# Kernel optimization log

Hardware: AMD Instinct MI355X
Metric: run time of the kernel (lower is better)

## Reference

```python
import jax, jax.numpy as jnp
from jax import lax

D_MODEL = 1024
BATCH = 16
SEQ = 256
DEPTH = 4
DEC_BATCH = 4
DEC_SEQ = 4096
PAST_LEN = 512

GRID_W = 64
D_MIX = D_MODEL
N_DIR = 2
RW_HEADS = 4
RW_HEAD = 64
RW_W = RW_HEADS * RW_HEAD
RW_DECAY_RANK = 64
RW_A_RANK = 64
RW_GATE_RANK = 128
RW_GN_EPS = 64e-5
RW_IN = 3 * RW_W + N_DIR * RW_DECAY_RANK + N_DIR * RW_A_RANK + RW_GATE_RANK
MLA_HEADS = 8
MLA_NOPE = 64
MLA_ROPE = 32
MLA_V = 64
MLA_Q_RANK = 256
MLA_KV_RANK = 128
MLA_SCALE = (MLA_NOPE + MLA_ROPE) ** -0.5
ROPE_BASE = 10000.0
ROPE_AXIS_PAIRS = MLA_ROPE // 4
Q_BLOCK = 128
GM_GROUPS = 4
GM_GROUP_W = 64
GM_W = GM_GROUPS * GM_GROUP_W
CHUNK = 128
N_IN = RW_IN + MLA_Q_RANK + MLA_KV_RANK + MLA_ROPE + 2 * GM_W
D_FF = -(-8 * D_MODEL // (3 * 256)) * 256
ALPHA = (2 * DEPTH) ** 0.25
BETA = (8 * DEPTH) ** -0.25
F32 = jnp.float32


def _layer_norm(x, g, b, eps=1e-5):
    xf = x.astype(F32)
    mu = jnp.mean(xf, -1, keepdims=True)
    var = jnp.mean(jnp.square(xf - mu), -1, keepdims=True)
    return ((xf - mu) * lax.rsqrt(var + eps) * g + b).astype(x.dtype)


def _rms_norm(x, g, eps=1e-6):
    xf = x.astype(F32)
    return (xf * lax.rsqrt(jnp.mean(xf * xf, -1, keepdims=True) + eps) * g).astype(x.dtype)


def _axial_rope_tables(n_tok):
    rows = n_tok // GRID_W
    rr, cc = jnp.meshgrid(jnp.arange(rows), jnp.arange(GRID_W), indexing='ij')
    rr = rr.reshape(-1).astype(F32)
    cc = cc.reshape(-1).astype(F32)
    inv = ROPE_BASE ** (-jnp.arange(ROPE_AXIS_PAIRS, dtype=F32) / ROPE_AXIS_PAIRS)
    ang = jnp.concatenate([rr[:, None] * inv, cc[:, None] * inv], -1)
    return jnp.cos(ang), jnp.sin(ang)


def _apply_rope(x, cos, sin):
    half = x.shape[-1] // 2
    x1 = x[..., :half].astype(F32)
    x2 = x[..., half:].astype(F32)
    return jnp.concatenate([x1 * cos - x2 * sin, x1 * sin + x2 * cos], -1).astype(x.dtype)


def _centred_conv3(z, w):
    zp = jnp.pad(z, ((0, 0), (1, 1), (0, 0)))
    return zp[:, :-2] * w[0] + zp[:, 1:-1] * w[1] + zp[:, 2:] * w[2]


def _adaln(cond, w, b):
    return jnp.einsum('bd,de->be', jax.nn.silu(cond), w) + b


def _split_proj(h, w_in, rw_conv):
    z = jnp.einsum('btd,dn->btn', h, w_in)
    z_rw = _centred_conv3(z[..., :RW_IN], rw_conv)
    o = RW_IN
    zq = z[..., o:o + MLA_Q_RANK]
    o += MLA_Q_RANK
    zkv = z[..., o:o + MLA_KV_RANK]
    o += MLA_KV_RANK
    zkr = z[..., o:o + MLA_ROPE]
    o += MLA_ROPE
    zu = z[..., o:o + GM_W]
    zv = z[..., o + GM_W:o + 2 * GM_W]
    return z_rw, zq, zkv, zkr, zu, zv


def _rwkv7_bidir(z, s0, p):
    B, T, _ = z.shape
    H, N = RW_HEADS, RW_HEAD
    r = z[..., :RW_W]
    k = z[..., RW_W:2 * RW_W]
    v = z[..., 2 * RW_W:3 * RW_W]
    o = 3 * RW_W
    xw = z[..., o:o + N_DIR * RW_DECAY_RANK].reshape(B, T, N_DIR, RW_DECAY_RANK)
    o += N_DIR * RW_DECAY_RANK
    xa = z[..., o:o + N_DIR * RW_A_RANK].reshape(B, T, N_DIR, RW_A_RANK)
    o += N_DIR * RW_A_RANK
    xg = z[..., o:o + RW_GATE_RANK]
    w_log = -jax.nn.softplus(-(p['rw_w0'] + jnp.einsum('btdr,drc->btdc', jnp.tanh(xw), p['rw_w2']))) - 0.5
    decay = jnp.exp(-jnp.exp(w_log.astype(F32)))
    a = jax.nn.sigmoid(p['rw_a0'] + jnp.einsum('btdr,drc->btdc', xa, p['rw_a2']))
    g = jnp.einsum('btr,rc->btc', jax.nn.sigmoid(xg), p['rw_g2'])
    kk = (k * p['rw_kk']).reshape(B, T, H, N).astype(F32)
    kk = kk * lax.rsqrt(jnp.maximum(jnp.sum(kk * kk, -1, keepdims=True), 1e-24))
    k_d = k[:, :, None, :] * (1 + (a - 1) * p['rw_ka'])

    def per_dir(t):
        return jnp.moveaxis(t.reshape(B, T, N_DIR, H, N).astype(F32), 2, 0)

    def shared(t):
        return jnp.broadcast_to(t.reshape(B, T, H, N).astype(F32), (N_DIR, B, T, H, N))

    def time_major(t):
        return jnp.moveaxis(jnp.stack([t[0], t[1][:, ::-1]]), 2, 0)

    xs = tuple(time_major(t) for t in (shared(r), per_dir(decay), per_dir(k_d), shared(v), shared(kk), per_dir(a)))

    def step(S, inp):
        r_t, w_t, k_t, v_t, kk_t, a_t = inp
        s_kk = jnp.einsum('dbhvk,dbhk->dbhv', S, -kk_t)
        S = S * w_t[..., None, :] + s_kk[..., :, None] * (kk_t * a_t)[..., None, :] + v_t[..., :, None] * k_t[..., None, :]
        return S, jnp.einsum('dbhvk,dbhk->dbhv', S, r_t)

    s_fin, out = lax.scan(step, s0.astype(F32), xs)
    out = jnp.moveaxis(out, 0, 2)
    y = out[0] + out[1][:, ::-1]
    mu = jnp.mean(y, -1, keepdims=True)
    var = jnp.mean(jnp.square(y - mu), -1, keepdims=True)
    y = ((y - mu) * lax.rsqrt(var + RW_GN_EPS)).reshape(B, T, RW_W) * p['rw_gn_g'] + p['rw_gn_b']
    rk = jnp.sum(r.reshape(B, T, 1, H, N) * k_d.reshape(B, T, N_DIR, H, N) * p['rw_rk'], axis=(2, 4))[..., None]
    bonus = (rk * v.reshape(B, T, H, N)).reshape(B, T, RW_W).astype(F32)
    return ((y + bonus) * g).astype(z.dtype), s_fin


def _mla_qk(zq, zkv, zkr, p):
    B, T, _ = zq.shape
    q = jnp.einsum('btr,rn->btn', _rms_norm(zq, p['mla_q_norm']), p['mla_q_up'])
    q = q.reshape(B, T, MLA_HEADS, MLA_NOPE + MLA_ROPE)
    ckv = _rms_norm(zkv, p['mla_kv_norm'])
    return q[..., :MLA_NOPE], q[..., MLA_NOPE:], ckv, zkr


def _mla_expand(ckv, kv_up):
    B, T, _ = ckv.shape
    kv = jnp.einsum('btr,rn->btn', ckv, kv_up).reshape(B, T, MLA_HEADS, MLA_NOPE + MLA_V)
    return kv[..., :MLA_NOPE], kv[..., MLA_NOPE:]


def _mla_attend(q_nope, q_rope, k_nope, k_rope, v):
    B, Tq, H, _ = q_nope.shape
    nb = Tq // Q_BLOCK
    qn = jnp.swapaxes(q_nope.reshape(B, nb, Q_BLOCK, H, MLA_NOPE), 0, 1)
    qr = jnp.swapaxes(q_rope.reshape(B, nb, Q_BLOCK, H, MLA_ROPE), 0, 1)

    def block(args):
        qn_i, qr_i = args
        s = jnp.einsum('bqhd,bkhd->bhqk', qn_i, k_nope) + jnp.einsum('bqhr,bkr->bhqk', qr_i, k_rope)
        prob = jax.nn.softmax(s.astype(F32) * MLA_SCALE, axis=-1).astype(v.dtype)
        return jnp.einsum('bhqk,bkhd->bqhd', prob, v)

    o = lax.map(block, (qn, qr))
    return jnp.swapaxes(o, 0, 1).reshape(B, Tq, H * MLA_V)


def _chunk_mlp(zu, zv, p):
    B, T, _ = zu.shape
    u = jax.nn.gelu(zu)
    vf = jax.nn.gelu(zv).reshape(B, T, GM_GROUPS, GM_GROUP_W).astype(F32)
    mu = jnp.mean(vf, -1, keepdims=True)
    var = jnp.mean(jnp.square(vf - mu), -1, keepdims=True)
    vn = ((vf - mu) * lax.rsqrt(var + 1e-5)).reshape(B, T, GM_W) * p['gm_norm_g'] + p['gm_norm_b']
    vc = vn.astype(zu.dtype).reshape(B, T // CHUNK, CHUNK, GM_GROUPS, GM_GROUP_W)
    s = jnp.einsum('gpq,bnqgc->bnpgc', p['gm_ws'], vc) + p['gm_bs'].T[:, :, None]
    return u * s.reshape(B, T, GM_W)


def _swiglu(h, w_in, w_out):
    gu = jnp.einsum('btd,df->btf', h, w_in)
    return jnp.einsum('btf,fd->btd', jax.nn.silu(gu[..., :D_FF]) * gu[..., D_FF:], w_out)


def _trunk_layer(x, mod, p, s0, rope, ctx):
    shift1, scale1, gate1, shift2, scale2, gate2 = jnp.split(mod[:, None, :], 6, axis=-1)
    h = x * (1 + scale1) + shift1
    z_rw, zq, zkv, zkr, zu, zv = _split_proj(h, p['w_in'], p['rw_conv'])
    y_rw, s_fin = _rwkv7_bidir(z_rw, s0, p)
    q_nope, q_rope, ckv, krope = _mla_qk(zq, zkv, zkr, p)
    k_nope, v = _mla_expand(ckv, p['mla_kv_up'])
    k_rope = krope
    if rope is not None:
        cos, sin = rope
        q_rope = _apply_rope(q_rope, cos[:, None, :], sin[:, None, :])
        k_rope = _apply_rope(krope, cos, sin)
    if ctx is not None:
        ckv_c, krope_c = ctx
        k_nope_c, v_c = _mla_expand(ckv_c, p['mla_kv_up'])
        k_nope = jnp.concatenate([k_nope, k_nope_c], 1)
        k_rope = jnp.concatenate([k_rope, krope_c], 1)
        v = jnp.concatenate([v, v_c], 1)
    y_mla = _mla_attend(q_nope, q_rope, k_nope, k_rope, v)
    y_gm = _chunk_mlp(zu, zv, p)
    mix = jnp.einsum('btm,md->btd', jnp.concatenate([y_rw, y_mla, y_gm], -1), p['w_out'])
    x = _layer_norm(ALPHA * x + gate1 * mix, p['ln1_g'], p['ln1_b'])
    ff = _swiglu(x * (1 + scale2) + shift2, p['ffn_w_in'], p['ffn_w_out'])
    x = _layer_norm(ALPHA * x + gate2 * ff, p['ln2_g'], p['ln2_b'])
    return x, ckv, krope, s_fin


def setup_inputs(seed: int = 0) -> dict:
    key = jax.random.key(seed)
    ks = iter(jax.random.split(key, 48))
    L = DEPTH

    def nrm(shape, std):
        return std * jax.random.normal(next(ks), shape, F32)

    def gain(shape):
        return 1.0 + nrm(shape, 0.05)

    return {
        'x_prompt': nrm((BATCH, SEQ, D_MODEL), 1.0),
        'x_sample': nrm((DEC_BATCH, DEC_SEQ, D_MODEL), 1.0),
        'cache_ckv': nrm((DEC_BATCH, L, PAST_LEN, MLA_KV_RANK), 1.0),
        'cache_krope': nrm((DEC_BATCH, L, PAST_LEN, MLA_ROPE), 1.0),
        'state_rwkv': nrm((DEC_BATCH, L, N_DIR, RW_HEADS, RW_HEAD, RW_HEAD), 0.5),
        'c': nrm((DEC_BATCH, D_MODEL), 1.0),
        'c_ctx': nrm((D_MODEL,), 1.0),
        'ada_w': nrm((L, D_MODEL, 6 * D_MODEL), 0.5 * D_MODEL ** -0.5),
        'ada_b': nrm((L, 6 * D_MODEL), 0.02),
        'w_in': nrm((L, D_MODEL, N_IN), D_MODEL ** -0.5),
        'rw_conv': jnp.array([0.25, 0.5, 0.25], F32)[None, :, None] + nrm((L, 3, RW_IN), 0.05),
        'rw_w0': jax.random.uniform(next(ks), (L, N_DIR, RW_W), F32, -6.0, -1.0),
        'rw_w2': nrm((L, N_DIR, RW_DECAY_RANK, RW_W), 0.1 * RW_DECAY_RANK ** -0.5),
        'rw_a0': nrm((L, N_DIR, RW_W), 0.1),
        'rw_a2': nrm((L, N_DIR, RW_A_RANK, RW_W), 0.1 * RW_A_RANK ** -0.5),
        'rw_g2': nrm((L, RW_GATE_RANK, RW_W), RW_GATE_RANK ** -0.5),
        'rw_kk': 0.85 + nrm((L, RW_W), 0.05),
        'rw_ka': gain((L, RW_W)),
# ... rest of the reference not shown
```

## Files before the change

### kernel.hip

```cpp
#include <hip/hip_runtime.h>
#include <hip/hip_cooperative_groups.h>
#include <cstdint>
#include <cstdio>
namespace cg = cooperative_groups;

typedef unsigned short bf16_t;
typedef short bf16x8 __attribute__((ext_vector_type(8)));
typedef float f32x4 __attribute__((ext_vector_type(4)));
typedef float f32x2 __attribute__((ext_vector_type(2)));
typedef float f32x16 __attribute__((ext_vector_type(16)));
typedef unsigned u32x4 __attribute__((ext_vector_type(4)));
typedef unsigned u32x2 __attribute__((ext_vector_type(2)));

#define M_ALL 20480
#define M_CTX 4096
#define DM 1024
#define NIN 2080
#define DFF 2816
#define ALPHA_F 1.6817928305074290f
#define QSCALE (0.10206207261596575f * 1.4426950408889634f)
#define LAS __attribute__((address_space(3)))
#ifndef DUP_P2
#define DUP_P2 1
#endif
// ... 65 lines not shown

__device__ __forceinline__ P getP(kargp_t& kp) {
    asm volatile("" : "+s"(kp));
    typedef const float* const __attribute__((address_space(4)))* inp_t;
    inp_t in = (inp_t)kp;
    P p;
    p.x_prompt = in[0]; p.x_sample = in[1]; p.cache_ckv = in[2]; p.cache_krope = in[3]; p.state_rwkv = in[4]; p.c = in[5]; p.c_ctx = in[6];
    p.ada_w = in[7]; p.ada_b = in[8]; p.w_in = in[9]; p.rw_conv = in[10]; p.rw_w0 = in[11]; p.rw_w2 = in[12]; p.rw_a0 = in[13]; p.rw_a2 = in[14];
    p.rw_g2 = in[15]; p.rw_kk = in[16]; p.rw_ka = in[17]; p.rw_rk = in[18]; p.rw_gn_g = in[19]; p.rw_gn_b = in[20]; p.q_norm = in[21]; p.q_up = in[22];
    p.kv_norm = in[23]; p.kv_up = in[24]; p.gm_g = in[25]; p.gm_b = in[26]; p.gm_ws = in[27]; p.gm_bs = in[28]; p.w_out = in[29]; p.ln1_g = in[30];
    p.ln1_b = in[31]; p.ffn_in = in[32]; p.ffn_out = in[33]; p.ln2_g = in[34]; p.ln2_b = in[35];
    p.out = (float*)in[36]; char* ws = (char*)in[37];
    p.bar = (unsigned*)(ws + OFF_BAR); p.ctr = (int*)(ws + OFF_CTR); p.mod = (float*)(ws + OFF_MOD); p.ropeC = (float*)(ws + OFF_ROPEC); p.ropeS = (float*)(ws + OFF_ROPES);
    p.CkvB = (bf16_t*)(ws + OFF_CKVB); p.WtIn = (bf16_t*)(ws + OFF_WTIN); p.WtQ = (bf16_t*)(ws + OFF_WTQ); p.WtKVn = (bf16_t*)(ws + OFF_WTKVN); p.WtKV = (bf16_t*)(ws + OFF_WTKV);
    p.WtOut = (bf16_t*)(ws + OFF_WTOUT); p.WtF1 = (bf16_t*)(ws + OFF_WTF1); p.WtF2 = (bf16_t*)(ws + OFF_WTF2); p.WsB = (bf16_t*)(ws + OFF_WSB); p.W2t = (bf16_t*)(ws + OFF_W2T);
    p.A2t = (bf16_t*)(ws + OFF_A2T); p.G2t = (bf16_t*)(ws + OFF_G2T); p.Z = (bf16_t*)(ws + OFF_Z); p.RKV = (bf16_t*)(ws + OFF_RKV); p.Ee = (bf16_t*)(ws + OFF_EE); p.Aa = (bf16_t*)(ws + OFF_AA);
    p.Gg = (bf16_t*)(ws + OFF_GG); p.Qb = (bf16_t*)(ws + OFF_QB); p.Kb = (bf16_t*)(ws + OFF_KB); p.Kc = (bf16_t*)(ws + OFF_KC); p.Vt = (bf16_t*)(ws + OFF_VT); p.Vtc = (bf16_t*)(ws + OFF_VTC);
    p.hbmix = (bf16_t*)(ws + OFF_HBMIX); p.hidden = (bf16_t*)(ws + OFF_HIDDEN); p.ydir = (float*)(ws + OFF_YDIR);
    return p;
}

__device__ __forceinline__ float bf2f(bf16_t b) { return __uint_as_float(((unsigned)b) << 16); }
__device__ __forceinline__ unsigned pack2(float lo, float hi) { unsigned r; asm("v_cvt_pk_bf16_f32 %0, %1, %2" : "=v"(r) : "v"(lo), "v"(hi)); return r; }
__device__ __forceinline__ bf16_t f2bf(float f) { return (bf16_t)(pack2(f, 0.f) & 0xffffu); }
__device__ __forceinline__ float lo_bf(unsigned w) { return __uint_as_float(w << 16); }
__device__ __forceinline__ float hi_bf(unsigned w) { return __uint_as_float(w & 0xffff0000u); }
__device__ __forceinline__ float sigmoidf_(float x) { return __builtin_amdgcn_rcpf(1.0f + __builtin_amdgcn_exp2f(-1.4426950408889634f * x)); }
__device__ __forceinline__ float tanhf_(float x) { float e = __builtin_amdgcn_exp2f(2.8853900817779268f * x); return 1.0f - 2.0f * __builtin_amdgcn_rcpf(e + 1.0f); }
__device__ __forceinline__ float geluf_(float x) { return 0.5f * x * (1.0f + tanhf_(0.7978845608028654f * (x + 0.044715f * x * x * x))); }
template <int CTRL> __device__ __forceinline__ float dpp_add(float x) {
    int y = __builtin_amdgcn_update_dpp(0, __float_as_int(x), CTRL, 0xf, 0xf, false);
    return x + __int_as_float(y);
}
__device__ __forceinline__ float red4(float x) { x = dpp_add<0xB1>(x); x = dpp_add<0x4E>(x); return x; }
__device__ __forceinline__ float red8(float x) { x = red4(x); x = dpp_add<0x141>(x); return x; }
__device__ __forceinline__ float red16(float x) { x = red8(x); x = dpp_add<0x140>(x); return x; }
__device__ __forceinline__ int opaque_tid() { int t = threadIdx.x; asm volatile("" : "+v"(t)); return t; }
__device__ __forceinline__ int modrow_of(int row) { return row < M_CTX ? 0 : 1 + ((row - M_CTX) >> 12); }

#define XB_TMO 128
#define XB_XCNT(j) (256 + 64 * (j))
#define XB_XSUB(j) (1280 + 64 * (j))
#define XB_XGEN(j) (2304 + 64 * (j))
#define XB_TOP 3328
#define XB_TOPGEN 3392
#define XCD_BAR_WORDS 3456
#define XB_SPIN_CAP (1u << 22)
__device__ __forceinline__ unsigned xb_ld(unsigned* p) { return __hip_atomic_load(p, __ATOMIC_RELAXED, __HIP_MEMORY_SCOPE_AGENT); }
__device__ __forceinline__ unsigned xb_add(unsigned* p, unsigned v) { return __hip_atomic_fetch_add(p, v, __ATOMIC_RELAXED, __HIP_MEMORY_SCOPE_AGENT); }
__device__ __forceinline__ unsigned xb_xcc_id() { return (unsigned)__builtin_amdgcn_s_getreg((3 << 11) | 20) & 0xFu; }
#define XB_SPIN(cond, bar) do { unsigned _sp = 0; while (cond) { __builtin_amdgcn_s_sleep(1); \
    if ((++_sp & 255u) == 0u) { if (xb_ld(&(bar)[XB_TMO])) break; if (_sp > XB_SPIN_CAP) { atomicAdd(&(bar)[XB_TMO], 1u); break; } } } } while (0)
struct XcdBarrier { unsigned* bar; unsigned x; volatile LAS unsigned* st; };
__device__ __forceinline__ XcdBarrier xcd_barrier_post(unsigned* bar, volatile LAS unsigned* st) {
    XcdBarrier b; b.bar = bar; b.x = xb_xcc_id(); b.st = st;
    if (threadIdx.x == 0) (void)xb_add(&bar[XB_XCNT(b.x)], 1u);
    return b;
}
__device__ __forceinline__ void xcd_barrier_complete(unsigned* bar, unsigned x, unsigned& nloc, unsigned& nx) {
    const unsigned G = gridDim.x * gridDim.y * gridDim.z;
    unsigned sum, cnt, mine, sp = 0u;
    for (;;) {
        sum = 0u; cnt = 0u; mine = 0u;
#pragma unroll
        for (unsigned j = 0; j < 16; ++j) { const unsigned c = xb_ld(&bar[XB_XCNT(j)]); sum += c; cnt += (c > 0u) ? 1u : 0u; mine = (j == x) ? c : mine; }
        if (sum == G) break;
        __builtin_amdgcn_s_sleep(1);
        if ((++sp & 255u) == 0u) { if (xb_ld(&bar[XB_TMO])) break; if (sp > XB_SPIN_CAP) { atomicAdd(&bar[XB_TMO], 1u); break; } }
    }
    nloc = mine > 0u ? mine : 1u; nx = cnt > 0u ? cnt : 1u;
}
__device__ __forceinline__ void xcd_barrier(const XcdBarrier& b) {
    asm volatile("s_waitcnt vmcnt(0)" ::: "memory");
    __syncthreads();
    if (threadIdx.x == 0) {
        unsigned* bar = b.bar;
        __builtin_amdgcn_s_waitcnt(0);
        unsigned nloc = b.st[0], nx = b.st[1];
        if (nloc == 0u) { xcd_barrier_complete(bar, b.x, nloc, nx); b.st[0] = nloc; b.st[1] = nx; }
        const unsigned old = xb_add(&bar[XB_XSUB(b.x)], 1u);
        const unsigned gen = old / nloc;
        if (old + 1u == (gen + 1u) * nloc) {
            __builtin_amdgcn_fence(__ATOMIC_RELEASE, "agent");
            asm volatile("s_waitcnt vmcnt(0)" ::: "memory");
            const unsigned og = xb_add(&bar[XB_TOP], 1u);
            const unsigned tg = og / nx;
            if (og + 1u == (tg + 1u) * nx) xb_add(&bar[XB_TOPGEN], 1u);
            else XB_SPIN(xb_ld(&bar[XB_TOPGEN]) == tg, bar);
            __builtin_amdgcn_fence(__ATOMIC_ACQUIRE, "agent");
            xb_add(&bar[XB_XGEN(b.x)], 1u);
            asm volatile("s_waitcnt vmcnt(0)" ::: "memory");
        } else {
            XB_SPIN(xb_ld(&bar[XB_XGEN(b.x)]) == gen, bar);
            __builtin_amdgcn_fence(__ATOMIC_ACQUIRE, "agent");
            asm volatile("s_waitcnt vmcnt(0)" ::: "memory");
        }
    }
    __syncthreads();
}

template <class Epi>
__device__ __forceinline__ void gemm128(const bf16_t* __restrict__ A, int lda, const bf16_t* __restrict__ B, int ldb, int K, char* smem, const Epi& epi) {
    const int tid = opaque_tid(), lane = tid & 63, wid = tid >> 6, wr = wid >> 1, wc = wid & 1, fr = lane & 15, fq = lane >> 4;
    f32x4 acc[4][4];
#pragma unroll
    for (int m = 0; m < 4; ++m)
#pragma unroll
        for (int n = 0; n < 4; ++n) acc[m][n] = (f32x4){0.f, 0.f, 0.f, 0.f};
    const int crow = tid >> 3, ckc = tid & 7;
    const bf16_t* ap = A + (size_t)crow * lda + ckc * 8;
    const bf16_t* bp = B + (size_t)crow * ldb + ckc * 8;
    u32x4 ra[4], rb[4];
#pragma unroll
    for (int i = 0; i < 4; ++i) { ra[i] = *(const u32x4*)(ap + (size_t)(32 * i) * lda); rb[i] = *(const u32x4*)(bp + (size_t)(32 * i) * ldb); }
    {
        char* sa = smem; char* sb = smem + TILE_BYTES;
#pragma unroll
        for (int i = 0; i < 4; ++i) { *(u32x4*)(sa + ((crow + 32 * i) * LDS_STRIDE + ckc * 8) * 2) = ra[i]; *(u32x4*)(sb + ((crow + 32 * i) * LDS_STRIDE + ckc * 8) * 2) = rb[i]; }
    }
    __syncthreads();
    const int nk = K >> 6;
    for (int kt = 0; kt < nk; ++kt) {
        const bool more = (kt + 1 < nk);
        if (more) {
            const int k0 = (kt + 1) << 6;
#pragma unroll
            for (int i = 0; i < 4; ++i) { ra[i] = *(const u32x4*)(ap + (size_t)(32 * i) * lda + k0); rb[i] = *(const u32x4*)(bp + (size_t)(32 * i) * ldb + k0); }
        }
        const char* sa = smem + (kt & 1) * 2 * TILE_BYTES; const char* sb = sa + TILE_BYTES;
#pragma unroll
        for (int ks = 0; ks < 2; ++ks) {
            bf16x8 af[4], bfr[4];
#pragma unroll
            for (int m = 0; m < 4; ++m) af[m] = *(const bf16x8*)(sa + ((wr * 64 + m * 16 + fr) * LDS_STRIDE + ks * 32 + fq * 8) * 2);
#pragma unroll
            for (int n = 0; n < 4; ++n) bfr[n] = *(const bf16x8*)(sb + ((wc * 64 + n * 16 + fr) * LDS_STRIDE + ks * 32 + fq * 8) * 2);
            __builtin_amdgcn_s_setprio(1);
#pragma unroll
            for (int m = 0; m < 4; ++m)
#pragma unroll
                for (int n = 0; n < 4; ++n) acc[m][n] = __builtin_amdgcn_mfma_f32_16x16x32_bf16(af[m], bfr[n], acc[m][n], 0, 0, 0);
            __builtin_amdgcn_s_setprio(0);
        }
        if (more) {
            char* da = smem + ((kt + 1) & 1) * 2 * TILE_BYTES; char* db = da + TILE_BYTES;
#pragma unroll
            for (int i = 0; i < 4; ++i) { *(u32x4*)(da + ((crow + 32 * i) * LDS_STRIDE + ckc * 8) * 2) = ra[i]; *(u32x4*)(db + ((crow + 32 * i) * LDS_STRIDE + ckc * 8) * 2) = rb[i]; }
        }
        __syncthreads();
    }
    epi(acc, wr * 64, wc * 64, fr, fq);
}

struct EpiZ {
    bf16_t* Z; int R0, C0;
    __device__ __forceinline__ void operator()(f32x4 (&acc)[4][4], int r0, int c0, int fr, int fq) const {
#pragma unroll
        for (int n = 0; n < 4; ++n) { const int col = C0 + c0 + n * 16 + fr; if (col < NIN) {
#pragma unroll
            for (int m = 0; m < 4; ++m)
#pragma unroll
                for (int j = 0; j < 4; ++j) Z[(size_t)(R0 + r0 + m * 16 + fq * 4 + j) * NIN + col] = f2bf(acc[m][n][j]); } }
    }
};
struct EpiQ {
    bf16_t* Q; const float* rs; const float* ropeC; const float* ropeS; int R0, C0;
    __device__ __forceinline__ void operator()(f32x4 (&acc)[4][4], int r0, int c0, int fr, int fq) const {
        const bool lat = R0 >= M_CTX;
#pragma unroll
        for (int n = 0; n < 4; ++n) {
            const int cb = C0 + c0 + n * 16; const int hcs = cb % 96;
            if (lat && hcs == 80) continue;
            const bool rot = lat && hcs == 64;
#pragma unroll
            for (int m = 0; m < 4; ++m)
#pragma unroll
                for (int j = 0; j < 4; ++j) {
                    const int rl = r0 + m * 16 + fq * 4 + j; const int row = R0 + rl; const float s = rs[rl] * QSCALE;
                    const float x1 = acc[m][n][j] * s;
                    if (rot) {
                        const float x2 = acc[m][(n + 1) & 3][j] * s; const int t = (row - M_CTX) & 4095;
                        const float cv = ropeC[t * 16 + fr], sv = ropeS[t * 16 + fr];
                        Q[(size_t)row * 768 + cb + fr] = f2bf(x1 * cv - x2 * sv);
                        Q[(size_t)row * 768 + cb + 16 + fr] = f2bf(x1 * sv + x2 * cv);
                    } else Q[(size_t)row * 768 + cb + fr] = f2bf(x1);
                }
        }
    }
};
struct EpiKV {
    bf16_t* Kd; bf16_t* Vd; const float* rs; int R0, C0; int seqshift; size_t vbase0;
    __device__ __forceinline__ void operator()(f32x4 (&acc)[4][4], int r0, int c0, int fr, int fq) const {
#pragma unroll
        for (int n = 0; n < 4; ++n) {
            const int col = C0 + c0 + n * 16 + fr;
#pragma unroll
            for (int m = 0; m < 4; ++m) {
                const int rl = r0 + m * 16 + fq * 4; const int row = R0 + rl;
                float v[4];
#pragma unroll
                for (int j = 0; j < 4; ++j) v[j] = acc[m][n][j] * (rs ? rs[rl + j] : 1.0f);
                if (col < 512) {
                    const int h = col >> 6, d = col & 63;
#pragma unroll
                    for (int j = 0; j < 4; ++j) Kd[(size_t)(row + j) * 768 + h * 96 + d] = f2bf(v[j]);
                } else {
                    const int vc = col - 512, h = vc >> 6, dv = vc & 63; const int b = row >> seqshift, t = row & ((1 << seqshift) - 1);
                    u32x2 w; w.x = pack2(v[0], v[1]); w.y = pack2(v[2], v[3]);
                    *(u32x2*)(Vd + vbase0 + ((size_t)((b * 8 + h) * 64 + dv) << seqshift) + t) = w;
                }
            }
        }
    }
};
struct EpiRes {
    float* X; const float* gate; int R0, C0;
    __device__ __forceinline__ void operator()(f32x4 (&acc)[4][4], int r0, int c0, int fr, int fq) const {
#pragma unroll
        for (int n = 0; n < 4; ++n) { const int col = C0 + c0 + n * 16 + fr; const float g = gate[col];
#pragma unroll
            for (int m = 0; m < 4; ++m)
#pragma unroll
                for (int j = 0; j < 4; ++j) { float* px = X + (size_t)(R0 + r0 + m * 16 + fq * 4 + j) * DM + col; *px = ALPHA_F * (*px) + g * acc[m][n][j]; } }
    }
};
struct EpiSwi {
    bf16_t* H; int R0, C0;
    __device__ __forceinline__ void operator()(f32x4 (&acc)[4][4], int r0, int c0, int fr, int fq) const {
        const int hb = (C0 + c0) >> 1;
#pragma unroll
        for (int n = 0; n < 2; ++n)
#pragma unroll
            for (int m = 0; m < 4; ++m)
#pragma unroll
                for (int j = 0; j < 4; ++j) { const float g = acc[m][n][j], u = acc[m][n + 2][j];
                    H[(size_t)(R0 + r0 + m * 16 + fq * 4 + j) * DFF + hb + n * 16 + fr] = f2bf(g * sigmoidf_(g) * u); }
    }
};

__device__ __forceinline__ void ada_unit(const P& p, int u, char* smem) {
    const int tid = opaque_tid(); const int l = u / 96, c0 = (u % 96) * 64;
    float* cs = (float*)smem;
    for (int i = tid; i < 5 * 1024; i += 256) { const int r = i >> 10, k = i & 1023; const float v = (r == 0) ? p.c_ctx[k] : p.c[(r - 1) * 1024 + k]; cs[i] = v * sigmoidf_(v); }
    __syncthreads();
    const int col = tid & 63, kq = tid >> 6;
    float s0 = 0.f, s1 = 0.f, s2 = 0.f, s3 = 0.f, s4 = 0.f;
    const float* w = p.ada_w + ((size_t)l * 1024 + kq * 256) * 6144 + c0 + col;
    const float* cq = cs + kq * 256;
    for (int k = 0; k < 256; ++k) { const float wv = w[(size_t)k * 6144]; s0 += cq[k] * wv; s1 += cq[1024 + k] * wv; s2 += cq[2048 + k] * wv; s3 += cq[3072 + k] * wv; s4 += cq[4096 + k] * wv; }
    float* red = cs + 5 * 1024;
    red[(kq * 5 + 0) * 64 + col] = s0; red[(kq * 5 + 1) * 64 + col] = s1; red[(kq * 5 + 2) * 64 + col] = s2; red[(kq * 5 + 3) * 64 + col] = s3; red[(kq * 5 + 4) * 64 + col] = s4;
    __syncthreads();
    for (int o = tid; o < 320; o += 256) { const int i = o >> 6, cc = o & 63;
        const float v = red[(0 * 5 + i) * 64 + cc] + red[(1 * 5 + i) * 64 + cc] + red[(2 * 5 + i) * 64 + cc] + red[(3 * 5 + i) * 64 + cc] + p.ada_b[l * 6144 + c0 + cc];
        p.mod[((size_t)l * 5 + i) * 6144 + c0 + cc] = v; }
    __syncthreads();
}
__device__ __forceinline__ int map_col(int kind, int n) {
    if (kind == 1) { const int blk = n >> 6, r = n & 63; return r < 32 ? blk * 32 + r : DFF + blk * 32 + (r - 32); }
    if (kind == 2) { if (n < 512) return (n >> 6) * 128 + (n & 63); const int vc = n - 512; return (vc >> 6) * 128 + 64 + (vc & 63); }
    return n;
}
__device__ __forceinline__ void conv_tile(const float* src, int ldsrc, bf16_t* dst, bf16_t* dst2, int Kdst, int n0, int k0, int kind, int Nvalid, const float* kscale, char* smem) {
    const int tid = opaque_tid(); float* tile = (float*)smem;
    { const int j = tid & 63, i0 = tid >> 6; const int n = n0 + j; const int sc = (n < Nvalid) ? map_col(kind, n) : -1;
#pragma unroll 4
      for (int ii = 0; ii < 16; ++ii) { const int i = i0 + 4 * ii; tile[i * 65 + j] = (sc >= 0) ? src[(size_t)(k0 + i) * ldsrc + sc] : 0.f; } }
    __syncthreads();
    { const int i = tid & 63, j0 = tid >> 6; const float ks = kscale ? kscale[k0 + i] : 1.f;
#pragma unroll 4
      for (int jj = 0; jj < 16; ++jj) { const int jx = j0 + 4 * jj; const float v = tile[i * 65 + jx];
          dst[(size_t)(n0 + jx) * Kdst + k0 + i] = f2bf(v * ks); if (dst2) dst2[(size_t)(n0 + jx) * Kdst + k0 + i] = f2bf(v); } }
    __syncthreads();
}
#define NCONV 3032
__device__ __forceinline__ void conv_unit(const P& p, int l, int u, char* smem) {
    const float* src; int ldsrc; bf16_t* dst; bf16_t* dst2 = nullptr; int Kdst, n0, k0, kind = 0, Nvalid; const float* kscale = nullptr;
    if (u < 544) { src = p.w_in + (size_t)l * 1024 * NIN; ldsrc = NIN; dst = p.WtIn; Kdst = 1024; n0 = (u / 16) * 64; k0 = (u % 16) * 64; Nvalid = NIN; }
    else if (u < 592) { u -= 544; src = p.q_up + (size_t)l * 256 * 768; ldsrc = 768; dst = p.WtQ; Kdst = 256; n0 = (u / 4) * 64; k0 = (u % 4) * 64; Nvalid = 768; kscale = p.q_norm + l * 256; }
    else if (u < 624) { u -= 592; src = p.kv_up + (size_t)l * 128 * 1024; ldsrc = 1024; dst = p.WtKVn; dst2 = p.WtKV; Kdst = 128; n0 = (u / 2) * 64; k0 = (u % 2) * 64; kind = 2; Nvalid = 1024; kscale = p.kv_norm + l * 128; }
    else if (u < 880) { u -= 624; src = p.w_out + (size_t)l * 1024 * 1024; ldsrc = 1024; dst = p.WtOut; Kdst = 1024; n0 = (u / 16) * 64; k0 = (u % 16) * 64; Nvalid = 1024; }
    else if (u < 2288) { u -= 880; src = p.ffn_in + (size_t)l * 1024 * 5632; ldsrc = 5632; dst = p.WtF1; Kdst = 1024; n0 = (u / 16) * 64; k0 = (u % 16) * 64; kind = 1; Nvalid = 5632; }
    else if (u < 2992) { u -= 2288; src = p.ffn_out + (size_t)l * DFF * 1024; ldsrc = 1024; dst = p.WtF2; Kdst = DFF; n0 = (u / 44) * 64; k0 = (u % 44) * 64; Nvalid = 1024; }
    else if (u < 3008) { u -= 2992; const float* sp = p.gm_ws + (size_t)l * 65536 + u * 4096; bf16_t* d = p.WsB + u * 4096; for (int i = threadIdx.x; i < 4096; i += 256) d[i] = f2bf(sp[i]); return; }
    else if (u < 3016) { u -= 3008; const int d = u >> 2; src = p.rw_w2 + ((size_t)l * 2 + d) * 64 * 256; ldsrc = 256; dst = p.W2t + d * 256 * 64; Kdst = 64; n0 = (u & 3) * 64; k0 = 0; Nvalid = 256; }
    else if (u < 3024) { u -= 3016; const int d = u >> 2; src = p.rw_a2 + ((size_t)l * 2 + d) * 64 * 256; ldsrc = 256; dst = p.A2t + d * 256 * 64; Kdst = 64; n0 = (u & 3) * 64; k0 = 0; Nvalid = 256; }
    else { u -= 3024; src = p.rw_g2 + (size_t)l * 128 * 256; ldsrc = 256; dst = p.G2t; Kdst = 128; n0 = (u / 2) * 64; k0 = (u % 2) * 64; Nvalid = 256; }
    conv_tile(src, ldsrc, dst, dst2, Kdst, n0, k0, kind, Nvalid, kscale, smem);
}
__device__ __forceinline__ void misc0_unit(const P& p, int u) {
    const int tid = opaque_tid();
    if (u < 16) {
        for (int e = tid; e < 4096; e += 256) { const int idx = u * 4096 + e; const int t = idx >> 4, i = idx & 15;
            const float pos = (float)((i < 8) ? (t >> 6) : (t & 63)); const float inv = exp2f(-(float)(i & 7) * 1.6609640474436813f);
            const float ang = pos * inv; const float kf = rintf(ang * 0.15915494309189535f);
            float r = fmaf(-kf, 6.28318548202514648f, ang); r = fmaf(-kf, -1.74845553e-7f, r);
            p.ropeC[idx] = __cosf(r); p.ropeS[idx] = __sinf(r); }
    } else {
        const int v = u - 16;
        for (int e = tid; e < 4096; e += 256) { const int idx = v * 4096 + e;
            const int c = idx & 127, t = (idx >> 7) & 511, b = (idx >> 16) & 3, l = idx >> 18;
            p.CkvB[idx] = f2bf(p.cache_ckv[(((size_t)b * 4 + l) * 512 + t) * 128 + c]); }
    }
}

__device__ __forceinline__ void ln_phase(const P& p, int l, int which) {
// ... 305 lines not shown
                OPq[s * 256] = fmaf(S[1], rr[1], S[0] * rr[0]);
            }
            __builtin_amdgcn_s_setprio(0);
        }
        __syncthreads();
        {
            const float* op = OUTP + (tok * 8 + cg8) * 32;
            f32x4 a0 = *(const f32x4*)(op), a1 = *(const f32x4*)(op + 4), a2 = *(const f32x4*)(op + 8), a3 = *(const f32x4*)(op + 12);
            f32x4 b0 = *(const f32x4*)(op + 16), b1 = *(const f32x4*)(op + 20), b2 = *(const f32x4*)(op + 24), b3 = *(const f32x4*)(op + 28);
            a0 = ((a0 + a1) + (a2 + a3)) + ((b0 + b1) + (b2 + b3));
            oreg = (a0[0] + a0[1]) + (a0[2] + a0[3]);
        }
    }
    p.ydir[((size_t)d * M_ALL + grow_prev) * 256 + h * 64 + rsl * 8 + cg8] = oreg;
    if (!lat) *(f32x2*)(p.out + 20971520 + 2097152 + 524288 + stoff) = S;
    __syncthreads();
}

#define KS_STRIDE 104
#define VS_STRIDE 72
#define KS_BYTES (64 * KS_STRIDE * 2)
#define ATT_STAGE (KS_BYTES + 64 * VS_STRIDE * 2)
__device__ __forceinline__ void attn_unit(const P& p, int u, char* smem) {
    const int tid = opaque_tid(), lane = tid & 63, wid = tid >> 6, q = lane & 31, hf = lane >> 5;
    int b, h, qt, qrow0, krow0, nown, ntot, Tv; size_t vbase, vcbase = 0; int kcrow0 = 0;
    if (u < 1024) { b = u >> 8; h = (u >> 5) & 7; qt = u & 31; krow0 = M_CTX + b * 4096; qrow0 = krow0 + qt * 128; nown = 64; ntot = 72; Tv = 4096;
        vbase = 2097152 + (size_t)(b * 8 + h) * 64 * 4096; kcrow0 = b * 512; vcbase = (size_t)(b * 8 + h) * 64 * 512; }
    else { const int v = u - 1024; b = v >> 4; h = (v >> 1) & 7; qt = v & 1; krow0 = b * 256; qrow0 = krow0 + qt * 128; nown = 4; ntot = 4; Tv = 256; vbase = (size_t)(b * 8 + h) * 64 * 256; }
    bf16x8 qf[6];
    { const bf16_t* qp = p.Qb + (size_t)(qrow0 + wid * 32 + q) * 768 + h * 96 + hf * 8;
#pragma unroll
      for (int ks = 0; ks < 6; ++ks) qf[ks] = *(const bf16x8*)(qp + ks * 16); }
    f32x16 oT[2];
#pragma unroll
    for (int i = 0; i < 16; ++i) { oT[0][i] = 0.f; oT[1][i] = 0.f; }
    float mrun = -1e30f, lrun = 0.f;
    u32x4 rk[3], rv[2];
    int krow[3], kc[3];
#pragma unroll
    for (int i = 0; i < 3; ++i) { const int c = tid + 256 * i; krow[i] = c / 12; kc[i] = c % 12; }
    const int vdv0 = tid >> 3, vkc = tid & 7;
#define ATT_LOAD(kt) do { const bf16_t* kptr; const bf16_t* vptr; int vstr; \
        if ((kt) < nown) { kptr = p.Kb + (size_t)(krow0 + (kt) * 64) * 768 + h * 96; vptr = p.Vt + vbase + (kt) * 64; vstr = Tv; } \
        else { kptr = p.Kc + (size_t)(kcrow0 + ((kt) - nown) * 64) * 768 + h * 96; vptr = p.Vtc + vcbase + ((kt) - nown) * 64; vstr = 512; } \
        _Pragma("unroll") for (int i = 0; i < 3; ++i) rk[i] = *(const u32x4*)(kptr + (size_t)krow[i] * 768 + kc[i] * 8); \
        _Pragma("unroll") for (int i = 0; i < 2; ++i) rv[i] = *(const u32x4*)(vptr + (size_t)(vdv0 + 32 * i) * vstr + vkc * 8); } while (0)
#define ATT_STORE(buf) do { char* Ks_ = smem + (buf) * ATT_STAGE; char* Vs_ = Ks_ + KS_BYTES; \
        _Pragma("unroll") for (int i = 0; i < 3; ++i) *(u32x4*)(Ks_ + (krow[i] * KS_STRIDE + kc[i] * 8) * 2) = rk[i]; \
        _Pragma("unroll") for (int i = 0; i < 2; ++i) *(u32x4*)(Vs_ + ((vdv0 + 32 * i) * VS_STRIDE + vkc * 8) * 2) = rv[i]; } while (0)
    ATT_LOAD(0); ATT_STORE(0);
    __syncthreads();
    for (int kt = 0; kt < ntot; ++kt) {
        const bool more = kt + 1 < ntot;
        if (more) ATT_LOAD(kt + 1);
        const char* Ks = smem + (kt & 1) * ATT_STAGE; const char* Vs = Ks + KS_BYTES;
        f32x16 sT[2];
#pragma unroll
        for (int i = 0; i < 16; ++i) { sT[0][i] = 0.f; sT[1][i] = 0.f; }
#pragma unroll
        for (int kb = 0; kb < 2; ++kb)
#pragma unroll
            for (int ks = 0; ks < 6; ++ks) { const bf16x8 kf = *(const bf16x8*)(Ks + ((kb * 32 + q) * KS_STRIDE + ks * 16 + hf * 8) * 2);
                sT[kb] = __builtin_amdgcn_mfma_f32_32x32x16_bf16(kf, qf[ks], sT[kb], 0, 0, 0); }
        float mx = sT[0][0];
#pragma unroll
        for (int i = 1; i < 16; ++i) mx = fmaxf(mx, sT[0][i]);
#pragma unroll
        for (int i = 0; i < 16; ++i) mx = fmaxf(mx, sT[1][i]);
        mx = fmaxf(mx, __shfl_xor(mx, 32));
        const float mnew = fmaxf(mrun, mx); const float alpha = __builtin_amdgcn_exp2f(mrun - mnew); const bool resc = __any(mnew > mrun); mrun = mnew;
        float psum = 0.f; bf16x8 pf[2][2];
#pragma unroll
        for (int kb = 0; kb < 2; ++kb)
#pragma unroll
            for (int s = 0; s < 2; ++s) { float e[8];
#pragma unroll
                for (int j = 0; j < 8; ++j) { e[j] = __builtin_amdgcn_exp2f(sT[kb][8 * s + j] - mnew); psum += e[j]; }
                u32x4 w; w.x = pack2(e[0], e[1]); w.y = pack2(e[2], e[3]); w.z = pack2(e[4], e[5]); w.w = pack2(e[6], e[7]);
                pf[kb][s] = __builtin_bit_cast(bf16x8, w); }
        lrun = lrun * alpha + psum;
        if (resc) {
#pragma unroll
            for (int i = 0; i < 16; ++i) { oT[0][i] *= alpha; oT[1][i] *= alpha; }
        }
#pragma unroll
        for (int kb = 0; kb < 2; ++kb)
#pragma unroll
            for (int s = 0; s < 2; ++s)
#pragma unroll
                for (int db = 0; db < 2; ++db) {
                    const char* vp = Vs + ((db * 32 + q) * VS_STRIDE + kb * 32 + 16 * s + 4 * hf) * 2;
                    const u32x2 lo = *(const u32x2*)vp, hi = *(const u32x2*)(vp + 16);
                    const u32x4 w = (u32x4){lo.x, lo.y, hi.x, hi.y};
                    oT[db] = __builtin_amdgcn_mfma_f32_32x32x16_bf16(__builtin_bit_cast(bf16x8, w), pf[kb][s], oT[db], 0, 0, 0);
                }
        if (more) ATT_STORE((kt + 1) & 1);
        __syncthreads();
    }
    const float lt = lrun + __shfl_xor(lrun, 32); const float inv = 1.0f / lt;
    bf16_t* op = p.hbmix + (size_t)(qrow0 + wid * 32 + q) * DM + 256 + h * 64;
#pragma unroll
    for (int db = 0; db < 2; ++db)
#pragma unroll
        for (int g = 0; g < 4; ++g) { u32x2 w; w.x = pack2(oT[db][4 * g] * inv, oT[db][4 * g + 1] * inv); w.y = pack2(oT[db][4 * g + 2] * inv, oT[db][4 * g + 3] * inv);
            *(u32x2*)(op + db * 32 + 8 * g + 4 * hf) = w; }
}

__device__ __forceinline__ void rwcomb_phase(const P& p, int l) {
    const int tid = opaque_tid(), lane = tid & 63, wid = tid >> 6; const int c = lane * 4;
    const f32x4 gng = *(const f32x4*)(p.rw_gn_g + l * 256 + c), gnb = *(const f32x4*)(p.rw_gn_b + l * 256 + c), kap = *(const f32x4*)(p.rw_ka + l * 256 + c), rkp = *(const f32x4*)(p.rw_rk + l * 256 + c);
    for (int row = blockIdx.x * 4 + wid; row < M_ALL; row += gridDim.x * 4) {
        const f32x4 y0 = *(const f32x4*)(p.ydir + (size_t)row * 256 + c), y1 = *(const f32x4*)(p.ydir + ((size_t)M_ALL + row) * 256 + c);
        f32x4 y = y0 + y1;
        float s = (y[0] + y[1]) + (y[2] + y[3]); s = red16(s); const float mu = s * (1.0f / 64.0f);
        const f32x4 dd = y - mu; float q2 = (dd[0] * dd[0] + dd[1] * dd[1]) + (dd[2] * dd[2] + dd[3] * dd[3]); q2 = red16(q2);
        const float rstd = rsqrtf(q2 * (1.0f / 64.0f) + 64e-5f);
        const f32x4 yn = dd * rstd * gng + gnb;
        const u32x2 rw = *(const u32x2*)(p.RKV + (size_t)row * 768 + c), kw = *(const u32x2*)(p.RKV + (size_t)row * 768 + 256 + c), vw = *(const u32x2*)(p.RKV + (size_t)row * 768 + 512 + c);
        const u32x2 a0w = *(const u32x2*)(p.Aa + (size_t)row * 256 + c), a1w = *(const u32x2*)(p.Aa + ((size_t)M_ALL + row) * 256 + c), gw = *(const u32x2*)(p.Gg + (size_t)row * 256 + c);
        const f32x4 r = (f32x4){lo_bf(rw.x), hi_bf(rw.x), lo_bf(rw.y), hi_bf(rw.y)}, k = (f32x4){lo_bf(kw.x), hi_bf(kw.x), lo_bf(kw.y), hi_bf(kw.y)}, v = (f32x4){lo_bf(vw.x), hi_bf(vw.x), lo_bf(vw.y), hi_bf(vw.y)};
        const f32x4 a0 = (f32x4){lo_bf(a0w.x), hi_bf(a0w.x), lo_bf(a0w.y), hi_bf(a0w.y)}, a1 = (f32x4){lo_bf(a1w.x), hi_bf(a1w.x), lo_bf(a1w.y), hi_bf(a1w.y)}, gt = (f32x4){lo_bf(gw.x), hi_bf(gw.x), lo_bf(gw.y), hi_bf(gw.y)};
        const f32x4 kds = k * (1.0f + (a0 - 1.0f) * kap) + k * (1.0f + (a1 - 1.0f) * kap);
        const f32x4 t4 = r * kds * rkp; float rk = (t4[0] + t4[1]) + (t4[2] + t4[3]); rk = red16(rk);
        const f32x4 o = (yn + rk * v) * gt;
        u32x2 w; w.x = pack2(o[0], o[1]); w.y = pack2(o[2], o[3]);
        *(u32x2*)(p.hbmix + (size_t)row * DM + c) = w;
    }
}


__device__ __forceinline__ bool xcd_tile(int i, int TT, int NT, int& mt, int& nt) {
    const int per = TT >> 3; if (i >= per) return false;
    const int t = (blockIdx.x & 7) * per + i; const int band = t / (8 * NT), rem = t - band * 8 * NT;
    nt = rem >> 3; mt = band * 8 + (rem & 7); return true;
}
__global__ void __launch_bounds__(256, 2) mega(Args a_unused) {
    extern __shared__ __attribute__((aligned(16))) char smem[];
    __shared__ uint4 xbw; __shared__ int s_unit;
    kargp_t kp = (kargp_t)__builtin_amdgcn_kernarg_segment_ptr();
    const int tid = threadIdx.x; const int G = gridDim.x;
    if (tid == 0) xbw = make_uint4(0u, 0u, 0u, 0u);
    __syncthreads();
    XcdBarrier xb;
    { const P p = getP(kp); xb = xcd_barrier_post(p.bar, (volatile LAS unsigned*)&xbw); }
    for (int u = blockIdx.x; u < 384 + NCONV + 272; u += G) {
        if (u < 384) { const P p = getP(kp); ada_unit(p, u, smem); } else if (u < 384 + NCONV) { const P p = getP(kp); conv_unit(p, 0, u - 384, smem); } else { const P p = getP(kp); misc0_unit(p, u - 384 - NCONV); }
    }
    cg::this_grid().sync();
    { const P p = getP(kp); ln_phase(p, 0, 0); }
    xcd_barrier(xb);
    float* rs = (float*)(smem + RS_OFF);
#pragma unroll 1
    for (int l = 0; l < 4; ++l) {
        for (int i = blockIdx.x >> 3; ; i += G >> 3) { int mt, nt; if (!xcd_tile(i, 160 * 17, 17, mt, nt)) break; const P p = getP(kp);
            EpiZ e{p.Z, mt * 128, nt * 128};
            gemm128(p.hbmix + (size_t)mt * 128 * DM, DM, p.WtIn + (size_t)nt * 128 * DM, DM, DM, smem, e); }
        xcd_barrier(xb);
        for (int rep2 = 0; rep2 < DUP_P2; ++rep2) {
        for (;;) {
            { const P pc = getP(kp); if (tid == 0) s_unit = atomicAdd(&pc.ctr[l * 4 + 0 + 2 * rep2], 1); }
            __syncthreads(); int u = s_unit; __syncthreads();
            if (u >= 320 + 960 + 1408 + 2816 + 640) break;
            if (u < 320) { const P p = getP(kp); rwprep_unit(p, l, u, smem); continue; }
            u -= 320;
            if (u < 960) { const P p = getP(kp); const int mt = u / 6, nt = u % 6;
                rowscale128(p.Z, mt * 128, ZQ, 256, 1e-6f, rs);
                EpiQ e{p.Qb, rs, p.ropeC, p.ropeS, mt * 128, nt * 128};
                gemm128(p.Z + (size_t)mt * 128 * NIN + ZQ, NIN, p.WtQ + (size_t)nt * 128 * 256, 256, 256, smem, e); __syncthreads(); continue; }
            u -= 960;
            if (u < 1280) { const P p = getP(kp); const int mt = u >> 3, nt = u & 7; const int R0 = mt * 128; const bool latr = R0 >= M_CTX;
                rowscale128(p.Z, R0, ZKV, 128, 1e-6f, rs);
                EpiKV e{latr ? p.Kb + (size_t)M_CTX * 768 : p.Kb, p.Vt, rs, latr ? R0 - M_CTX : R0, nt * 128, latr ? 12 : 8, latr ? (size_t)2097152 : (size_t)0};
                gemm128(p.Z + (size_t)R0 * NIN + ZKV, NIN, p.WtKVn + (size_t)nt * 128 * 128, 128, 128, smem, e); __syncthreads(); continue; }
            u -= 1280;
            if (u < 128) { const P p = getP(kp); const int mt = u >> 3, nt = u & 7;
                EpiKV e{p.Kc, p.Vtc, nullptr, mt * 128, nt * 128, 9, (size_t)0};
                gemm128(p.CkvB + ((size_t)l * 2048 + mt * 128) * 128, 128, p.WtKV + (size_t)nt * 128 * 128, 128, 128, smem, e); continue; }
            u -= 128;
            if (u < 2816) { const P p = getP(kp); small_unit(p, l, u); continue; }
            u -= 2816;
            { const P p = getP(kp); gmlp_unit(p, l, u, smem); }
        }
        xcd_barrier(xb);
        }
        for (int rep3 = 0; rep3 < DUP_P3; ++rep3) {
        for (;;) {
            { const P pc = getP(kp); if (tid == 0) s_unit = atomicAdd(&pc.ctr[l * 4 + 1 + 2 * rep3], 1); }
            __syncthreads(); int u = s_unit; __syncthreads();
            if (u >= NSCAN + 1280) break;
#ifdef PROBE_SCAN_ONLY
            if (rep3 == 1 && u >= NSCAN) break;
#endif
#ifdef PROBE_ATTN_ONLY
            if (rep3 == 1 && u < NSCAN) continue;
#endif
            if (u < NSCAN) { const P p = getP(kp); scan_unit(p, l, u, smem); } else { const P p = getP(kp); attn_unit(p, u - NSCAN, smem); }
        }
        xcd_barrier(xb);
        }
        { const P p = getP(kp); rwcomb_phase(p, l); }
        xcd_barrier(xb);
        for (int i = blockIdx.x >> 3; ; i += G >> 3) { int mt, nt; if (!xcd_tile(i, 160 * 8, 8, mt, nt)) break; const P p = getP(kp);
            EpiRes e{p.out, p.mod + ((size_t)l * 5 + modrow_of(mt * 128)) * 6144 + 2048, mt * 128, nt * 128};
            gemm128(p.hbmix + (size_t)mt * 128 * DM, DM, p.WtOut + (size_t)nt * 128 * DM, DM, DM, smem, e); }
        xcd_barrier(xb);
        { const P p = getP(kp); ln_phase(p, l, 1); }
        xcd_barrier(xb);
        for (int rep5 = 0; rep5 < DUP_P5; ++rep5)
        for (int i = blockIdx.x >> 3; ; i += G >> 3) { int mt, nt; if (!xcd_tile(i, 160 * 44, 44, mt, nt)) break; const P p = getP(kp);
            EpiSwi e{p.hidden, mt * 128, nt * 128};
            gemm128(p.hbmix + (size_t)mt * 128 * DM, DM, p.WtF1 + (size_t)nt * 128 * DM, DM, DM, smem, e); }
        xcd_barrier(xb);
        for (int i = blockIdx.x >> 3; ; i += G >> 3) { int mt, nt; if (!xcd_tile(i, 160 * 8, 8, mt, nt)) break; const P p = getP(kp);
            EpiRes e{p.out, p.mod + ((size_t)l * 5 + modrow_of(mt * 128)) * 6144 + 5120, mt * 128, nt * 128};
            gemm128(p.hidden + (size_t)mt * 128 * DFF, DFF, p.WtF2 + (size_t)nt * 128 * DFF, DFF, DFF, smem, e); }
        xcd_barrier(xb);
        { const P p = getP(kp); ln_phase(p, l, 2); }
        if (l < 3) { for (int u = blockIdx.x; u < NCONV; u += G) { const P p = getP(kp); conv_unit(p, l + 1, u, smem); } }
        xcd_barrier(xb);
    }
}

extern "C" void kernel_launch(void* const* d_in, const int* in_sizes, int n_in, void* d_out, int out_size, void* d_ws, size_t ws_size, hipStream_t stream) {
    static int grid_blocks = 0;
    if (!grid_blocks) {
        int dev = 0, cus = 0, per_cu = 0;
        (void)hipGetDevice(&dev);
        (void)hipDeviceGetAttribute(&cus, hipDeviceAttributeMultiprocessorCount, dev);
        (void)hipFuncSetAttribute((const void*)mega, hipFuncAttributeMaxDynamicSharedMemorySize, SMEM_BYTES);
        (void)hipOccupancyMaxActiveBlocksPerMultiprocessor(&per_cu, (const void*)mega, 256, SMEM_BYTES);
        if (per_cu > 2) per_cu = 2;
        if (per_cu < 1) per_cu = 1;
        grid_blocks = (cus * per_cu) & ~7;
    }
    if (WS_TOTAL > ws_size) { fprintf(stderr, "kernel_launch: workspace too small: need %zu have %zu\n", (size_t)WS_TOTAL, ws_size); return; }
    Args a{};
    for (int i = 0; i < 36; ++i) a.in[i] = (const float*)d_in[i];
    a.out = (float*)d_out; a.ws = (char*)d_ws;
    (void)hipMemsetAsync((char*)d_ws + OFF_BAR, 0, 16384 + 4096, stream);
    void* args[] = {&a};
    hipError_t e = hipLaunchCooperativeKernel((const void*)mega, dim3(grid_blocks), dim3(256), args, SMEM_BYTES, stream);
    if (e != hipSuccess) fprintf(stderr, "cooperative launch failed: %s (grid %d)\n", hipGetErrorString(e), grid_blocks);
}
```

Measured before the change: 7.792 ms.

## Use 256x128 GEMM tiles for input projection and FFN up-projection

Adds a gemm256 routine in which each 256-thread block computes a 256x128 output tile, with each wave holding two 64x64 accumulator sets. The routine uses a BK=32 double-buffered LDS pipeline. The input projection and SwiGLU up-projection phases now use it, which halves the M-tile count and doubles B-fragment reuse per LDS load. The aim is less global and LDS traffic per FLOP. In exchange it doubles the accumulator registers, which may cut occupancy under the two-blocks-per-CU launch bound. It also takes more k-steps with smaller K chunks and leaves fewer tiles to spread across the grid.

```diff
diff --git a/kernel.hip b/kernel.hip
--- a/kernel.hip
+++ b/kernel.hip
@@ -241,6 +241,76 @@
     epi(acc, wr * 64, wc * 64, fr, fq);
 }
 
+
+#define L2_STRIDE 40
+#define A2_BYTES (256 * L2_STRIDE * 2)
+#define B2_BYTES (128 * L2_STRIDE * 2)
+#define ST2_BYTES (A2_BYTES + B2_BYTES)
+template <class Epi>
+__device__ __forceinline__ void gemm256(const bf16_t* __restrict__ A, int lda, const bf16_t* __restrict__ B, int ldb, int K, char* smem, const Epi& epi) {
+    const int tid = opaque_tid(), lane = tid & 63, wid = tid >> 6, wr = wid >> 1, wc = wid & 1, fr = lane & 15, fq = lane >> 4;
+    f32x4 acc[2][4][4];
+#pragma unroll
+    for (int hh = 0; hh < 2; ++hh)
+#pragma unroll
+        for (int m = 0; m < 4; ++m)
+#pragma unroll
+            for (int n = 0; n < 4; ++n) acc[hh][m][n] = (f32x4){0.f, 0.f, 0.f, 0.f};
+    const int crow = tid >> 2, ckc = tid & 3;
+    const bf16_t* ap = A + (size_t)crow * lda + ckc * 8;
+    const bf16_t* bp = B + (size_t)crow * ldb + ckc * 8;
+    u32x4 ra[4], rb[2];
+#pragma unroll
+    for (int i = 0; i < 4; ++i) ra[i] = *(const u32x4*)(ap + (size_t)(64 * i) * lda);
+#pragma unroll
+    for (int i = 0; i < 2; ++i) rb[i] = *(const u32x4*)(bp + (size_t)(64 * i) * ldb);
+    {
+        char* sa = smem; char* sb = smem + A2_BYTES;
+#pragma unroll
+        for (int i = 0; i < 4; ++i) *(u32x4*)(sa + ((crow + 64 * i) * L2_STRIDE + ckc * 8) * 2) = ra[i];
+#pragma unroll
+        for (int i = 0; i < 2; ++i) *(u32x4*)(sb + ((crow + 64 * i) * L2_STRIDE + ckc * 8) * 2) = rb[i];
+    }
+    __syncthreads();
+    const int nk = K >> 5;
+    for (int kt = 0; kt < nk; ++kt) {
+        const bool more = (kt + 1 < nk);
+        if (more) {
+            const int k0 = (kt + 1) << 5;
+#pragma unroll
+            for (int i = 0; i < 4; ++i) ra[i] = *(const u32x4*)(ap + (size_t)(64 * i) * lda + k0);
+#pragma unroll
+            for (int i = 0; i < 2; ++i) rb[i] = *(const u32x4*)(bp + (size_t)(64 * i) * ldb + k0);
+        }
+        const char* sa = smem + (kt & 1) * ST2_BYTES; const char* sb = sa + A2_BYTES;
+        bf16x8 bfr[4];
+#pragma unroll
+        for (int n = 0; n < 4; ++n) bfr[n] = *(const bf16x8*)(sb + ((wc * 64 + n * 16 + fr) * L2_STRIDE + fq * 8) * 2);
+#pragma unroll
+        for (int hh = 0; hh < 2; ++hh) {
+            bf16x8 af[4];
+#pragma unroll
+            for (int m = 0; m < 4; ++m) af[m] = *(const bf16x8*)(sa + ((wr * 128 + hh * 64 + m * 16 + fr) * L2_STRIDE + fq * 8) * 2);
+            __builtin_amdgcn_s_setprio(1);
+#pragma unroll
+            for (int m = 0; m < 4; ++m)
+#pragma unroll
+                for (int n = 0; n < 4; ++n) acc[hh][m][n] = __builtin_amdgcn_mfma_f32_16x16x32_bf16(af[m], bfr[n], acc[hh][m][n], 0, 0, 0);
+            __builtin_amdgcn_s_setprio(0);
+        }
+        if (more) {
+            char* da = smem + ((kt + 1) & 1) * ST2_BYTES; char* db = da + A2_BYTES;
+#pragma unroll
+            for (int i = 0; i < 4; ++i) *(u32x4*)(da + ((crow + 64 * i) * L2_STRIDE + ckc * 8) * 2) = ra[i];
+#pragma unroll
+            for (int i = 0; i < 2; ++i) *(u32x4*)(db + ((crow + 64 * i) * L2_STRIDE + ckc * 8) * 2) = rb[i];
+        }
+        __syncthreads();
+    }
+    epi(acc[0], wr * 128, wc * 64, fr, fq);
+    epi(acc[1], wr * 128 + 64, wc * 64, fr, fq);
+}
+
 struct EpiZ {
     bf16_t* Z; int R0, C0;
     __device__ __forceinline__ void operator()(f32x4 (&acc)[4][4], int r0, int c0, int fr, int fq) const {
@@ -852,9 +922,9 @@
     float* rs = (float*)(smem + RS_OFF);
 #pragma unroll 1
     for (int l = 0; l < 4; ++l) {
-        for (int i = blockIdx.x >> 3; ; i += G >> 3) { int mt, nt; if (!xcd_tile(i, 160 * 17, 17, mt, nt)) break; const P p = getP(kp);
-            EpiZ e{p.Z, mt * 128, nt * 128};
-            gemm128(p.hbmix + (size_t)mt * 128 * DM, DM, p.WtIn + (size_t)nt * 128 * DM, DM, DM, smem, e); }
+        for (int i = blockIdx.x >> 3; ; i += G >> 3) { int mt, nt; if (!xcd_tile(i, 80 * 17, 17, mt, nt)) break; const P p = getP(kp);
+            EpiZ e{p.Z, mt * 256, nt * 128};
+            gemm256(p.hbmix + (size_t)mt * 256 * DM, DM, p.WtIn + (size_t)nt * 128 * DM, DM, DM, smem, e); }
         xcd_barrier(xb);
         for (int rep2 = 0; rep2 < DUP_P2; ++rep2) {
         for (;;) {
@@ -907,9 +977,9 @@
         { const P p = getP(kp); ln_phase(p, l, 1); }
         xcd_barrier(xb);
         for (int rep5 = 0; rep5 < DUP_P5; ++rep5)
-        for (int i = blockIdx.x >> 3; ; i += G >> 3) { int mt, nt; if (!xcd_tile(i, 160 * 44, 44, mt, nt)) break; const P p = getP(kp);
-            EpiSwi e{p.hidden, mt * 128, nt * 128};
-            gemm128(p.hbmix + (size_t)mt * 128 * DM, DM, p.WtF1 + (size_t)nt * 128 * DM, DM, DM, smem, e); }
+        for (int i = blockIdx.x >> 3; ; i += G >> 3) { int mt, nt; if (!xcd_tile(i, 80 * 44, 44, mt, nt)) break; const P p = getP(kp);
+            EpiSwi e{p.hidden, mt * 256, nt * 128};
+            gemm256(p.hbmix + (size_t)mt * 256 * DM, DM, p.WtF1 + (size_t)nt * 128 * DM, DM, DM, smem, e); }
         xcd_barrier(xb);
         for (int i = blockIdx.x >> 3; ; i += G >> 3) { int mt, nt; if (!xcd_tile(i, 160 * 8, 8, mt, nt)) break; const P p = getP(kp);
             EpiRes e{p.out, p.mod + ((size_t)l * 5 + modrow_of(mt * 128)) * 6144 + 5120, mt * 128, nt * 128};
```

Result: faster. 7.634 ms (-2.0%).
